# Performance work log

Hardware: AMD Instinct MI355X
Metric: run time of the kernel (lower is better)

Reference implementation:

```python
"""Hybrid decoder block: parallel multi-scale causal pooling mixer and native sparse attention (NSA),
merged by per-channel sigmoid gates (Griffin-style), followed by one output projection.

Inputs: x (BATCH, SEQ, D_MODEL) float32 plus per-layer parameters stacked over DEPTH.
Output: (BATCH, SEQ, D_MODEL) = final RMSNorm of the residual stream.
"""
import jax, jax.numpy as jnp
from jax import lax
import numpy as np

D_MODEL = 2048
BATCH = 1
SEQ = 8192
DEPTH = 1

POOL_WIDTH = D_MODEL // 2
POOL_WINDOWS = (2, 4, 8, 16)
N_POOL_GROUPS = len(POOL_WINDOWS)
POOL_GROUP = POOL_WIDTH // N_POOL_GROUPS
N_Q_HEADS = 16
N_KV_HEADS = 4
GROUP = N_Q_HEADS // N_KV_HEADS
HEAD_DIM = D_MODEL // N_Q_HEADS
NSA_WIDTH = N_Q_HEADS * HEAD_DIM
KV_WIDTH = N_KV_HEADS * HEAD_DIM
CMP_BLOCK = 32
CMP_STRIDE = 16
CMP_HIDDEN = 2 * HEAD_DIM
SEL_BLOCK = 64
N_SEL = 16
WINDOW = 512
Q_BLOCK = 128
ROPE_THETA = 10000.0
EPS = 1e-6
NEG = -1e30
FORCE = 1e6
N_BRANCHES = 2
IN_SPLITS = (POOL_WIDTH, POOL_WIDTH, NSA_WIDTH, KV_WIDTH, KV_WIDTH, KV_WIDTH, KV_WIDTH,
             KV_WIDTH, KV_WIDTH, NSA_WIDTH, 3 * N_Q_HEADS)
D_IN = sum(IN_SPLITS)


def rmsnorm(x, w):
    xf = x.astype(jnp.float32)
    y = xf * lax.rsqrt(jnp.mean(xf * xf, axis=-1, keepdims=True) + EPS)
    return (y * w.astype(jnp.float32)).astype(x.dtype)


def rope(x, pos):
    half = HEAD_DIM // 2
    inv = ROPE_THETA ** (-jnp.arange(half, dtype=jnp.float32) / half)
    ang = pos.astype(jnp.float32)[:, None] * inv[None, :]
    cos = jnp.cos(ang)[None, :, None, :]
    sin = jnp.sin(ang)[None, :, None, :]
    xf = x.astype(jnp.float32)
    x1, x2 = xf[..., :half], xf[..., half:]
    return jnp.concatenate([x1 * cos - x2 * sin, x2 * cos + x1 * sin], axis=-1).astype(x.dtype)


def pool_mixer(u, mix, scale):
    b, s, _ = u.shape
    ug = u.reshape(b, s, N_POOL_GROUPS, POOL_GROUP)
    uf = ug.astype(jnp.float32)
    c = jnp.pad(jnp.cumsum(uf, axis=1), ((0, 0), (1, 0), (0, 0), (0, 0)))
    t = np.arange(s)
    win = np.array(POOL_WINDOWS)
    lo = np.maximum(t[:, None] + 1 - win[None, :], 0)
    cnt = jnp.asarray(np.minimum(t[:, None] + 1, win[None, :]).astype(np.float32))
    c_lo = c[:, lo, np.arange(N_POOL_GROUPS)[None, :]]
    mean = (c[:, 1:] - c_lo) / cnt[None, :, :, None]
    pooled = (mean - uf).astype(u.dtype)
    z = jnp.einsum("bsgc,gcd->bsgd", pooled, mix).reshape(b, s, POOL_WIDTH)
    return z * scale


def compress(kraw, pe, w1, w2):
    s = kraw.shape[1]
    n_cmp = (s - CMP_BLOCK) // CMP_STRIDE + 1
    idx = np.arange(n_cmp)[:, None] * CMP_STRIDE + np.arange(CMP_BLOCK)[None, :]
    kb = kraw[:, idx] + pe[None, None, :, None, :]
    hdn = jax.nn.silu(jnp.einsum("bnlhd,ldf->bnhf", kb, w1))
    return jnp.einsum("bnhf,fe->bnhe", hdn, w2)


def nsa_attention(q, kc, vc, ks, vs, kw, vw, gates):
    b, s = q.shape[0], q.shape[1]
    n_cmp = kc.shape[1]
    n_blk = s // SEL_BLOCK
    n_sel = min(N_SEL, n_blk)
    scale = HEAD_DIM ** -0.5
    cmp_end = jnp.arange(n_cmp) * CMP_STRIDE + CMP_BLOCK - 1
    ratio = SEL_BLOCK // CMP_STRIDE
    sub = CMP_BLOCK // CMP_STRIDE
    sel_idx = (np.arange(n_blk)[:, None, None] * ratio + np.arange(ratio)[None, :, None]
               - np.arange(sub)[None, None, :]).reshape(n_blk, ratio * sub)
    sel_valid = jnp.asarray((sel_idx >= 0) & (sel_idx < n_cmp))
    sel_idx = np.clip(sel_idx, 0, n_cmp - 1)
    ks_blk = ks.reshape(b, n_blk, SEL_BLOCK, N_KV_HEADS, HEAD_DIM).transpose(0, 3, 1, 2, 4)
    vs_blk = vs.reshape(b, n_blk, SEL_BLOCK, N_KV_HEADS, HEAD_DIM).transpose(0, 3, 1, 2, 4)
    kw_pad = jnp.pad(kw, ((0, 0), (WINDOW, 0), (0, 0), (0, 0)))
    vw_pad = jnp.pad(vw, ((0, 0), (WINDOW, 0), (0, 0), (0, 0)))
    gather = jax.vmap(jax.vmap(lambda kt, ix: kt[ix]))
    jblk = jnp.arange(n_blk)

    def block(i):
        s0 = i * Q_BLOCK
        qb = lax.dynamic_slice_in_dim(q, s0, Q_BLOCK, axis=1)
        gb = lax.dynamic_slice_in_dim(gates, s0, Q_BLOCK, axis=1)
        tpos = s0 + jnp.arange(Q_BLOCK)
        sc = jnp.einsum("bqhgd,bnhd->bhgqn", qb, kc, preferred_element_type=jnp.float32) * scale
        cvalid = cmp_end[None, :] <= tpos[:, None]
        p_c = jnp.where(cvalid, jax.nn.softmax(jnp.where(cvalid, sc, NEG), axis=-1), 0.0)
        o_c = jnp.einsum("bhgqn,bnhe->bqhge", p_c.astype(vc.dtype), vc)
        imp_c = p_c.sum(axis=2)
        imp = jnp.where(sel_valid, imp_c[..., sel_idx], 0.0).sum(-1)
        jt = (tpos // SEL_BLOCK)[:, None]
        forced = (jblk[None, :] == 0) | (jblk[None, :] == jt) | (jblk[None, :] == jt - 1)
        imp = jnp.where(forced, FORCE, imp)
        imp = jnp.where(jblk[None, :] > jt, NEG, imp)
        _, top = lax.top_k(imp, n_sel)
        kg = gather(ks_blk, top)
        vg = gather(vs_blk, top)
        kpos = top[..., None] * SEL_BLOCK + jnp.arange(SEL_BLOCK)
        svalid = kpos <= tpos[None, None, :, None, None]
        ss = jnp.einsum("bqhgd,bhqnld->bhgqnl", qb, kg, preferred_element_type=jnp.float32) * scale
        ss = jnp.where(svalid[:, :, None], ss, NEG)
        p_s = jax.nn.softmax(ss.reshape(ss.shape[:4] + (-1,)), axis=-1).reshape(ss.shape)
        o_s = jnp.einsum("bhgqnl,bhqnle->bqhge", p_s.astype(vg.dtype), vg)
        kwb = lax.dynamic_slice_in_dim(kw_pad, s0, WINDOW + Q_BLOCK, axis=1)
        vwb = lax.dynamic_slice_in_dim(vw_pad, s0, WINDOW + Q_BLOCK, axis=1)
        wpos = s0 - WINDOW + jnp.arange(WINDOW + Q_BLOCK)
        diff = tpos[:, None] - wpos[None, :]
        wvalid = (diff >= 0) & (diff < WINDOW) & (wpos[None, :] >= 0)
        sw = jnp.einsum("bqhgd,bkhd->bhgqk", qb, kwb, preferred_element_type=jnp.float32) * scale
        p_w = jax.nn.softmax(jnp.where(wvalid, sw, NEG), axis=-1)
        o_w = jnp.einsum("bhgqk,bkhe->bqhge", p_w.astype(vwb.dtype), vwb)
        return gb[..., 0:1] * o_c + gb[..., 1:2] * o_s + gb[..., 2:3] * o_w

    out = lax.map(block, jnp.arange(s // Q_BLOCK))
    return out.transpose(1, 0, 2, 3, 4, 5).reshape(b, s, NSA_WIDTH)


def setup_inputs(seed: int = 0) -> dict:
    key = jax.random.key(seed)
    ks = jax.random.split(key, 20)
    f32 = jnp.float32
    nrm = lambda k, shape, fan: jax.random.normal(k, shape, f32) * (fan ** -0.5)
    L = DEPTH
    return {
        "x": jax.random.normal(ks[0], (BATCH, SEQ, D_MODEL), f32),
        "norm_w": 1.0 + 0.05 * jax.random.normal(ks[1], (L, D_MODEL), f32),
        "w_in": nrm(ks[2], (L, D_MODEL, D_IN), D_MODEL),
        "pool_mix": nrm(ks[3], (L, N_POOL_GROUPS, POOL_GROUP, POOL_GROUP), POOL_GROUP),
        "pool_scale": 1.0 + 0.1 * jax.random.normal(ks[4], (L, POOL_WIDTH), f32),
        "cmp_pe_k": 0.1 * jax.random.normal(ks[5], (L, CMP_BLOCK, HEAD_DIM), f32),
        "cmp_w1_k": nrm(ks[6], (L, CMP_BLOCK, HEAD_DIM, CMP_HIDDEN), CMP_BLOCK * HEAD_DIM),
        "cmp_w2_k": nrm(ks[7], (L, CMP_HIDDEN, HEAD_DIM), CMP_HIDDEN),
        "cmp_pe_v": 0.1 * jax.random.normal(ks[8], (L, CMP_BLOCK, HEAD_DIM), f32),
        "cmp_w1_v": nrm(ks[9], (L, CMP_BLOCK, HEAD_DIM, CMP_HIDDEN), CMP_BLOCK * HEAD_DIM),
        "cmp_w2_v": nrm(ks[10], (L, CMP_HIDDEN, HEAD_DIM), CMP_HIDDEN),
        "w_pool_out": nrm(ks[11], (L, POOL_WIDTH, D_MODEL), POOL_WIDTH),
        "w_nsa_out": nrm(ks[12], (L, NSA_WIDTH, D_MODEL), NSA_WIDTH),
        "w_merge": nrm(ks[13], (L, D_MODEL, N_BRANCHES * D_MODEL), D_MODEL),
        "b_merge": 0.01 * jax.random.normal(ks[14], (L, N_BRANCHES * D_MODEL), f32),
        "w_out": nrm(ks[15], (L, D_MODEL, D_MODEL), D_MODEL),
        "final_norm_w": 1.0 + 0.05 * jax.random.normal(ks[16], (D_MODEL,), f32),
    }


def reference(x, norm_w, w_in, pool_mix, pool_scale, cmp_pe_k, cmp_w1_k, cmp_w2_k,
              cmp_pe_v, cmp_w1_v, cmp_w2_v, w_pool_out, w_nsa_out, w_merge, b_merge,
              w_out, final_norm_w):
    b, s, _ = x.shape
    pos = jnp.arange(s)
    n_cmp = (s - CMP_BLOCK) // CMP_STRIDE + 1
    cmp_pos = jnp.arange(n_cmp) * CMP_STRIDE + CMP_BLOCK - 1
    split_at = np.cumsum(IN_SPLITS)[:-1].tolist()
    for layer in range(DEPTH):
        h = rmsnorm(x, norm_w[layer])
        proj = h @ w_in[layer]
        (u_pool, g_pool, q, kc_raw, vc_raw, k_sel, v_sel, k_win, v_win,
         g_nsa, g_br) = jnp.split(proj, split_at, axis=-1)
        y_pool = pool_mixer(u_pool, pool_mix[layer], pool_scale[layer]) * jax.nn.silu(g_pool)
        y_a = y_pool @ w_pool_out[layer]
        heads = lambda t, n: t.reshape(b, s, n, HEAD_DIM)
        qh = rope(heads(q, N_Q_HEADS), pos).reshape(b, s, N_KV_HEADS, GROUP, HEAD_DIM)
        kc = rope(compress(heads(kc_raw, N_KV_HEADS), cmp_pe_k[layer], cmp_w1_k[layer],
                           cmp_w2_k[layer]), cmp_pos)
        vc = compress(heads(vc_raw, N_KV_HEADS), cmp_pe_v[layer], cmp_w1_v[layer], cmp_w2_v[layer])
        ksh = rope(heads(k_sel, N_KV_HEADS), pos)
        kwh = rope(heads(k_win, N_KV_HEADS), pos)
        gates = jax.nn.sigmoid(g_br).reshape(b, s, N_KV_HEADS, GROUP, 3)
        o_nsa = nsa_attention(qh, kc, vc, ksh, heads(v_sel, N_KV_HEADS), kwh,
                              heads(v_win, N_KV_HEADS), gates)
        y_b = (o_nsa * jax.nn.silu(g_nsa)) @ w_nsa_out[layer]
        gm = jax.nn.sigmoid(h @ w_merge[layer] + b_merge[layer]).reshape(b, s, N_BRANCHES, D_MODEL)
        merged = gm[:, :, 0] * y_a + gm[:, :, 1] * y_b
        x = x + merged @ w_out[layer]
    return rmsnorm(x, final_norm_w)
```

## Files before the change

kernel.hip:

```cpp
#include <hip/hip_runtime.h>
#include <cstdio>
#include <cstdint>

#define LAS __attribute__((address_space(3)))
#define GAS __attribute__((address_space(1)))
typedef unsigned short bf16_t;
typedef short bf16x8 __attribute__((ext_vector_type(8)));
typedef short s16x4 __attribute__((ext_vector_type(4)));
typedef float f32x4 __attribute__((ext_vector_type(4)));
typedef float f32x16 __attribute__((ext_vector_type(16)));
typedef unsigned u32x4 __attribute__((ext_vector_type(4)));
typedef unsigned u32x2 __attribute__((ext_vector_type(2)));
typedef float f32x2_t __attribute__((ext_vector_type(2)));
typedef __bf16 bf16x2_t __attribute__((ext_vector_type(2)));

#ifndef EXP_QKT2
#define EXP_QKT2 0
#endif
#ifndef DUP_PHASE
#define DUP_PHASE -1
#endif
#ifndef N_LAUNCHES_PER_PHASE
#define N_LAUNCHES_PER_PHASE 0
#endif
// ... 800 lines not shown
#define st_k1 sg.k1
#define st_v0 sg.v0
#define st_v1 sg.v1
    float m_reg = st.m, l_reg = st.l;
#define SLOAD(j) do { const size_t k0_ = (size_t)(j) * 64; st_k0 = *(const bf16x8*)(Kp + (k0_ + sr) * ld + sc); st_k1 = *(const bf16x8*)(Kp + (k0_ + 32 + sr) * ld + sc); \
        if (HASV) { st_v0 = *(const bf16x8*)(Vp + (k0_ + sr) * ld + sc); st_v1 = *(const bf16x8*)(Vp + (k0_ + 32 + sr) * ld + sc); } } while (0)
#define SWRITE(kof, vof) do { *(LAS bf16x8*)(K_lds + (kof) + kws) = st_k0; *(LAS bf16x8*)(K_lds + (kof) + kws + 32 * 256) = st_k1; \
        if (HASV) { *(LAS bf16x8*)(V_lds + (vof) + vst0) = st_v0; *(LAS bf16x8*)(V_lds + (vof) + vst1) = st_v1; } } while (0)
    const bool late = HASV && wid >= 4;
    bf16x8 pa0, pa1, pa2, pa3;
    SWRITE(0, 0);
    __syncthreads();
    int kof = 0, vof = 0, vprev = 0;
    for (int idx = 0; idx < NT; ++idx) {
        const int j = j_lo + idx, kb = j * 64;
        if (idx + 1 < NT) SLOAD(j + 1);
        if (HASV && late && idx > 0) { SBAR(); VF8 vf; pv_read0(vf, vb0 + vprev); pv_tile(o, vb0 + vprev, pa0, pa1, pa2, pa3, vf); SBAR(); }
        f32x16 p0, p1; qkt(p0, p1, K_lds + kof, r32, hi, qr);
        VF8 vfe; if (HASV && !late) { SBAR(); pv_read0(vfe, vb0 + vof); SBAR(); }
#if EXP_QKT2
        asm volatile("" : "+v"(p0), "+v"(p1)); SBAR(); qkt(p0, p1, K_lds + kof, r32, hi, qr);
#endif
        if (MODE == M_C1 || MODE == M_C2) { const int nmax1 = ((t - 31) >> 4) + 1; mask_range(p0, p1, kb + 4 * hi, (unsigned)(nmax1 > 0 ? nmax1 : 0)); }
        else if (MODE == M_S) { if (j == Tq) mask_range(p0, p1, kb + 4 * hi, (unsigned)(t + 1));
                                else { const unsigned w_ = (j >> 5) == 0 ? sel.x : (j >> 5) == 1 ? sel.y : (j >> 5) == 2 ? sel.z : sel.w; mask_row(p0, p1, ((w_ >> (j & 31)) & 1u) != 0u); } }
        else { if (j == Tq || j + 8 <= Tq) mask_range(p0, p1, kb + 4 * hi - (t - 511), 512u); }
        if (MODE == M_C1) { const float pmax = rowmax32(p0, p1); const float mn = fmaxf(m_reg, pmax); const float alpha = __builtin_amdgcn_exp2f((m_reg - mn) * C2); m_reg = mn;
            const float mnL = -mn * C2;
#pragma unroll
            for (int r = 0; r < 16; ++r) { p0[r] = __builtin_amdgcn_exp2f(fmaf(p0[r], C2, mnL)); p1[r] = __builtin_amdgcn_exp2f(fmaf(p1[r], C2, mnL)); }
            l_reg = l_reg * alpha + rowsum32(p0, p1); }
        else if (MODE == M_C2) { const float mnL = -m_reg * C2;
#pragma unroll
            for (int r = 0; r < 16; ++r) { p0[r] = __builtin_amdgcn_exp2f(fmaf(p0[r], C2, mnL)) * invl; p1[r] = __builtin_amdgcn_exp2f(fmaf(p1[r], C2, mnL)) * invl; }
            if (do_imp) { LAS unsigned* imp = (LAS unsigned*)(lds + L_IMP) + ((wid & 1) * 32 + r32) * IMP_LD + 16 * j + hi;
#pragma unroll
                for (int k = 0; k < 4; ++k) {
                    { const float e_ = p0[4 * k + 3], a_ = 2.f * (p0[4 * k] + p0[4 * k + 1] + p0[4 * k + 2]) + e_;
                      LADD(imp + 2 * k, (unsigned)(a_ * 67108864.f + 0.5f)); LADD(imp + 2 * k + 1, (unsigned)(e_ * 67108864.f + 0.5f)); }
                    { const float e_ = p1[4 * k + 3], a_ = 2.f * (p1[4 * k] + p1[4 * k + 1] + p1[4 * k + 2]) + e_;
                      LADD(imp + 8 + 2 * k, (unsigned)(a_ * 67108864.f + 0.5f)); LADD(imp + 8 + 2 * k + 1, (unsigned)(e_ * 67108864.f + 0.5f)); } } }
            pack_p(p0, p1, pa0, pa1, pa2, pa3); }
        else { const float pmax = rowmax32(p0, p1); float mn, alpha;
            if (__builtin_expect(__all((pmax - m_reg) * SCALE <= THR), 1)) { mn = m_reg; alpha = 1.f; }
            else { mn = fmaxf(m_reg, pmax); alpha = __builtin_amdgcn_exp2f((m_reg - mn) * C2); m_reg = mn; }
            const float mnL = -mn * C2;
#pragma unroll
            for (int r = 0; r < 16; ++r) { p0[r] = __builtin_amdgcn_exp2f(fmaf(p0[r], C2, mnL)); p1[r] = __builtin_amdgcn_exp2f(fmaf(p1[r], C2, mnL)); }
            l_reg = l_reg * alpha + rowsum32(p0, p1);
            pack_p(p0, p1, pa0, pa1, pa2, pa3);
            if (__any(alpha < 1.f)) { if (hi == 0) al_l[r32] = alpha; asm volatile("s_waitcnt lgkmcnt(0)" ::: "memory");
#pragma unroll
                for (int d_ = 0; d_ < 4; ++d_)
#pragma unroll
                    for (int r = 0; r < 16; ++r) o[d_][r] *= al_l[crow(r, hi)]; } }
        if (HASV && !late) { SBAR(); pv_tile(o, vb0 + vof, pa0, pa1, pa2, pa3, vfe); }
        const int kn = kof ^ SHM_K, vn = (vof == 2 * SHM_V) ? 0 : vof + SHM_V;
        if (idx + 1 < NT) { SWRITE(kn, vn); }
        __syncthreads();
        vprev = vof; kof = kn; vof = vn;
    }
    if (HASV) { if (late) { SBAR(); VF8 vf; pv_read0(vf, vb0 + vprev); pv_tile(o, vb0 + vprev, pa0, pa1, pa2, pa3, vf); } __syncthreads(); }
    st.m = m_reg; st.l = l_reg;
#undef SLOAD
#undef SWRITE
#undef st_k0
#undef st_k1
#undef st_v0
#undef st_v1
}

typedef int v8i __attribute__((ext_vector_type(8)));
struct Stage8 { u32x4 k, v; };
constexpr int SHM8 = 8192;
constexpr float THR8 = 0.5f;
__device__ __forceinline__ f32x16 mfma8(v8i a, v8i b, f32x16 c) { return __builtin_amdgcn_mfma_scale_f32_32x32x64_f8f6f4(a, b, c, 0, 0, 0, 0x7F7F7F7F, 0, 0x7F7F7F7F); }
__device__ __forceinline__ int k8_off(int key, int c) { return key * 128 + ((c ^ ((key >> 1) & 7)) << 4); }
__device__ __forceinline__ int v8_off(int d, int c) { return d * 64 + ((c ^ ((d >> 2) & 3)) << 4); }
__device__ __forceinline__ void stage_load8(Stage8& sg, const unsigned char* K8h, const unsigned char* V8Th, int j) {
    const int tid = otid();
    sg.k = *(const u32x4*)(K8h + (size_t)(64 * j + (tid >> 3)) * 512 + (tid & 7) * 16); sg.v = *(const u32x4*)(V8Th + (size_t)j * 8192 + tid * 16);
}
__device__ __forceinline__ v8i ld_v8i(const LAS unsigned char* a, const LAS unsigned char* b) { const u32x4 x = *(const LAS u32x4*)a, y = *(const LAS u32x4*)b; return (v8i){(int)x.x, (int)x.y, (int)x.z, (int)x.w, (int)y.x, (int)y.y, (int)y.z, (int)y.w}; }
template <int MODE>
__device__ __forceinline__ void attn_pass8(LAS unsigned char* lds, const unsigned char* K8h, const unsigned char* V8Th, int j_lo, int j_hi, const v8i* qf, int t, int Tq, const u32x4 sel,
                                           RowState& st, f32x16* o, f32x16& ol, Stage8& sg0) {
    const int tid = otid(), wid = __builtin_amdgcn_readfirstlane(tid >> 6), lane = tid & 63, r32 = lane & 31, hi = lane >> 5;
    LAS unsigned char* V_lds = lds + L_V; LAS unsigned char* K_lds = lds + L_K;
    LAS float* wsf = (LAS float*)(lds + L_WS) + wid * 64; LAS float* al_l = wsf + 32;
    const int kws = k8_off(tid >> 3, tid & 7), vws = v8_off(tid >> 2, tid & 3);
    const int NT = j_hi - j_lo;
    float m_reg = st.m;
#define SWRITE8(SG, kof, vof) do { *(LAS u32x4*)(K_lds + (kof) + kws) = (SG).k; *(LAS u32x4*)(V_lds + (vof) + vws) = (SG).v; } while (0)
    const bool late = wid >= 4;
    v8i pa; Stage8 sg1;
    const v8i ones = {0x38383838, 0x38383838, 0x38383838, 0x38383838, 0x38383838, 0x38383838, 0x38383838, 0x38383838};
    SWRITE8(sg0, 0, 0);
    __syncthreads();
    if (NT > 1) stage_load8(sg1, K8h, V8Th, j_lo + 1);
    int kof = 0, vof = 0, vprev = 0;
#define PV8(vo) do { const LAS unsigned char* vb_ = V_lds + (vo);                                                                      \
        _Pragma("unroll") for (int d0 = 0; d0 < 4; ++d0) { const int d_ = d0 * 32 + r32;                                               \
            o[d0] = mfma8(pa, ld_v8i(vb_ + v8_off(d_, 2 * hi), vb_ + v8_off(d_, 2 * hi + 1)), o[d0]); }                                \
        ol = mfma8(pa, ones, ol); } while (0)
#define TILE8(idx, SGL, SGW) do { const int j = j_lo + (idx), kb = j * 64;                                                               \
        if ((idx) + 2 < NT) stage_load8(SGL, K8h, V8Th, j + 2);                                                                        \
        if (late && (idx) > 0) { SBAR(); PV8(vprev); SBAR(); }                                                                         \
        f32x16 p0 = f32x16{}, p1 = f32x16{};                                                                                           \
        { const LAS unsigned char* kb_ = K_lds + kof;                                                                                  \
          _Pragma("unroll") for (int ks = 0; ks < 2; ++ks) {                                                                           \
              p0 = mfma8(ld_v8i(kb_ + k8_off(r32, 4 * ks + 2 * hi), kb_ + k8_off(r32, 4 * ks + 2 * hi + 1)), qf[ks], p0);               \
              p1 = mfma8(ld_v8i(kb_ + k8_off(32 + r32, 4 * ks + 2 * hi), kb_ + k8_off(32 + r32, 4 * ks + 2 * hi + 1)), qf[ks], p1); } } \
        bool rowkeep = true;                                                                                                           \
        if (MODE == M_S) { if (j == Tq) mask_range(p0, p1, kb + 4 * hi, (unsigned)(t + 1));                                             \
                           else { const unsigned w_ = (j >> 5) == 0 ? sel.x : (j >> 5) == 1 ? sel.y : (j >> 5) == 2 ? sel.z : sel.w; rowkeep = ((w_ >> (j & 31)) & 1u) != 0u; } } \
        else { if (j == Tq || j + 8 <= Tq) mask_range(p0, p1, kb + 4 * hi - (t - 511), 512u); }                                          \
        { float pmax = rowmax32(p0, p1); if (MODE == M_S) pmax = rowkeep ? pmax : -__builtin_inff(); float mn, alpha;                  \
          if (__builtin_expect(__all((pmax - m_reg) * SCALE <= THR8), 1)) { mn = m_reg; alpha = 1.f; }                                 \
          else { mn = fmaxf(m_reg, pmax); alpha = __builtin_amdgcn_exp2f((m_reg - mn) * C2); m_reg = mn; }                             \
          float mnL = 8.0f - mn * C2;                                                                                                  \
          if (MODE == M_S) mnL = rowkeep ? mnL : -__builtin_inff();                                                                    \
          _Pragma("unroll") for (int r = 0; r < 16; ++r) { p0[r] = __builtin_amdgcn_exp2f(fmaf(p0[r], C2, mnL)); p1[r] = __builtin_amdgcn_exp2f(fmaf(p1[r], C2, mnL)); } \
          _Pragma("unroll") for (int q = 0; q < 4; ++q) { pa[q] = (int)cvt4_fp8(p0[4 * q], p0[4 * q + 1], p0[4 * q + 2], p0[4 * q + 3]); pa[4 + q] = (int)cvt4_fp8(p1[4 * q], p1[4 * q + 1], p1[4 * q + 2], p1[4 * q + 3]); } \
          if (__any(alpha < 1.f)) { if (hi == 0) al_l[r32] = alpha; asm volatile("s_waitcnt lgkmcnt(0)" ::: "memory");                 \
              _Pragma("unroll") for (int r = 0; r < 16; ++r) { const float a_ = al_l[crow(r, hi)]; o[0][r] *= a_; o[1][r] *= a_; o[2][r] *= a_; o[3][r] *= a_; ol[r] *= a_; } } } \
        if (!late) { SBAR(); PV8(vof); }                                                                                               \
        const int kn = kof ^ SHM8, vn = (vof == 2 * SHM8) ? 0 : vof + SHM8;                                                            \
        if ((idx) + 1 < NT) { SWRITE8(SGW, kn, vn); }                                                                                  \
        __syncthreads();                                                                                                               \
        vprev = vof; kof = kn; vof = vn; } while (0)
    int idx = 0;
    for (; idx + 1 < NT; idx += 2) { TILE8(idx, sg0, sg1); TILE8(idx + 1, sg1, sg0); }
    if (idx < NT) TILE8(idx, sg0, sg1);
    if (late) { SBAR(); PV8(vprev); }
    __syncthreads();
    st.m = m_reg;
#undef TILE8
#undef PV8
#undef SWRITE8
}

template <int MODE, bool USE_OL>
__device__ __forceinline__ void branch_out(LAS unsigned char* lds, const f32x16* o, float rowscale, bf16_t* onsa_w, const bf16_t* gn_w, const f32x16 ol, unsigned char* onsa8_w = nullptr) {
    const int tid = otid(), wid = __builtin_amdgcn_readfirstlane(tid >> 6), lane = tid & 63, r32 = lane & 31, hi = lane >> 5;
    LAS float* li_l = (LAS float*)(lds + L_WS) + wid * 64;
    if (hi == 0) li_l[r32] = rowscale; asm volatile("s_waitcnt lgkmcnt(0)" ::: "memory");
    LAS unsigned* stg = (LAS unsigned*)(lds + wid * 8192);
#pragma unroll
    for (int r = 0; r < 16; ++r) { const int orow = crow(r, hi); float sc = li_l[orow]; if (USE_OL) sc = ol[r] > 0.f ? sc * __builtin_amdgcn_rcpf(ol[r]) : 0.f;
#pragma unroll
        for (int d0 = 0; d0 < 4; ++d0) { const float v = o[d0][r] * sc; const float vn = dpp_x1f(v);
            if ((r32 & 1) == 0) stg[orow * 64 + d0 * 16 + (r32 >> 1)] = cvtpk(v, vn); } }
    asm volatile("s_waitcnt lgkmcnt(0)" ::: "memory");
    u32x4 val[8], prev[8], gq[8];
#pragma unroll
    for (int i = 0; i < 8; ++i) val[i] = *(const LAS u32x4*)(stg + (i * 4 + (lane >> 4)) * 64 + (lane & 15) * 4);
    int rb = lane >> 4; asm volatile("" : "+v"(rb));
    bf16_t* gp_ = onsa_w + (size_t)rb * 2048 + (lane & 15) * 8; const bf16_t* gg_ = gn_w + (size_t)rb * 2048 + (lane & 15) * 8;
    unsigned char* o8_ = onsa8_w + (size_t)rb * 2048 + (lane & 15) * 8;
    if (MODE >= 1) {
#pragma unroll
        for (int i = 0; i < 8; ++i) prev[i] = *(const u32x4*)(gp_ + (size_t)i * 4 * 2048); }
    if (MODE == 2) {
#pragma unroll
        for (int i = 0; i < 8; ++i) gq[i] = *(const u32x4*)(gg_ + (size_t)i * 4 * 2048); }
#pragma unroll
    for (int i = 0; i < 8; ++i) { u32x4 w = val[i];
        if (MODE >= 1) { f32x4 a0, a1, b0, b1; unpack8(val[i], a0, a1); unpack8(prev[i], b0, b1); a0 = a0 + b0; a1 = a1 + b1;
            if (MODE == 2) { f32x4 g0, g1; unpack8(gq[i], g0, g1); a0 = a0 * g0; a1 = a1 * g1; }
            w = pack8(a0, a1); }
        if (MODE == 2) { f32x4 a0, a1; unpack8(w, a0, a1); u32x2 w8; w8.x = cvt4_fp8(sat8(a0[0] * ONSA_SCALE), sat8(a0[1] * ONSA_SCALE), sat8(a0[2] * ONSA_SCALE), sat8(a0[3] * ONSA_SCALE));
            w8.y = cvt4_fp8(sat8(a1[0] * ONSA_SCALE), sat8(a1[1] * ONSA_SCALE), sat8(a1[2] * ONSA_SCALE), sat8(a1[3] * ONSA_SCALE)); *(u32x2*)(o8_ + (size_t)i * 4 * 2048) = w8; }
        else *(u32x4*)(gp_ + (size_t)i * 4 * 2048) = w; }
    __syncthreads();
}

__device__ __forceinline__ void attn_unit(LAS unsigned char* lds, unsigned char* ws, int h, int Tq) {
    const int tid = otid(), wid = __builtin_amdgcn_readfirstlane(tid >> 6), lane = tid & 63, r32 = lane & 31, hi = lane >> 5;
    const int g = wid >> 1, tl = (wid & 1) * 32 + r32, t = Tq * 64 + tl, hq = 4 * h + g;
    const bf16_t* Q = (const bf16_t*)(ws + WS_Q); const bf16_t* GBR = (const bf16_t*)(ws + WS_GBR);
    bf16_t* onsa_w = (bf16_t*)(ws + WS_ONSA) + (size_t)(Tq * 64 + (wid & 1) * 32) * 2048 + hq * 128; const bf16_t* gn_w = (const bf16_t*)(ws + WS_GN) + (size_t)(Tq * 64 + (wid & 1) * 32) * 2048 + hq * 128;
    bf16x8 qr[8];
#pragma unroll
    for (int d0 = 0; d0 < 8; ++d0) qr[d0] = *(const bf16x8*)(Q + (size_t)t * 2048 + hq * 128 + d0 * 16 + hi * 8);
    const float g_c = bf2f(GBR[(size_t)t * 256 + hq * 3 + 0]), g_s = bf2f(GBR[(size_t)t * 256 + hq * 3 + 1]), g_w = bf2f(GBR[(size_t)t * 256 + hq * 3 + 2]);
    const bool big = Tq >= 16;
    LAS unsigned* IMP = (LAS unsigned*)(lds + L_IMP);
    if (big) { for (int i = tid; i < 64 * IMP_LD; i += 512) IMP[i] = 0u; }
    const u32x4 nosel = {0u, 0u, 0u, 0u};
    f32x16 o[4]; Stage sg;
    {
        const bf16_t* Kc = (const bf16_t*)(ws + WS_KC) + (size_t)h * 512 * 128; const bf16_t* Vc = (const bf16_t*)(ws + WS_VC) + (size_t)h * 512 * 128;
        const int ntc = ((4 * Tq + 2) >> 6) + 1;
        RowState stc{-1e30f, 0.f};
        stage_load(sg, Kc, Vc, 128, 0, false);
        attn_pass<M_C1>(lds, Kc, Vc, 128, 0, ntc, qr, t, Tq, nosel, stc, 0.f, o, false, sg);
        stage_load(sg, Kc, Vc, 128, 0, true);
        const float invl = stc.l > 0.f ? 1.0f / stc.l : 0.f;
#pragma unroll
        for (int d = 0; d < 4; ++d) o[d] = f32x16{};
        attn_pass<M_C2>(lds, Kc, Vc, 128, 0, ntc, qr, t, Tq, nosel, stc, invl, o, big, sg);
        branch_out<0, false>(lds, o, g_c, onsa_w, gn_w, f32x16{});
    }
    {
        LAS unsigned short* SELM = (LAS unsigned short*)(lds + L_SELM);
        int tok = tid >> 3, sub = tid & 7; asm volatile("" : "+v"(tok), "+v"(sub));
        unsigned bits = 0u;
        if (big) {
            unsigned kv[16];
#pragma unroll
            for (int e = 0; e < 16; ++e) { const int j = sub * 16 + e; const unsigned v = IMP[tok * IMP_LD + j]; kv[e] = (j >= 1 && j <= Tq - 2) ? v + 1u : 0u; }
            for (int round = 0; round < 13; ++round) {
                unsigned bv = kv[0]; int bj = 0;
#pragma unroll
                for (int e = 1; e < 16; ++e) { const bool gt = kv[e] > bv; bv = gt ? kv[e] : bv; bj = gt ? e : bj; }
                bj += sub * 16;
#pragma unroll
                for (int st_ = 0; st_ < 3; ++st_) { const unsigned ov = st_ == 0 ? dpp_x1(bv) : st_ == 1 ? dpp_x2(bv) : dpp_m8(bv); const int oj = (int)(st_ == 0 ? dpp_x1((unsigned)bj) : st_ == 1 ? dpp_x2((unsigned)bj) : dpp_m8((unsigned)bj));
                    const bool take = (ov > bv) || (ov == bv && oj < bj); bv = take ? ov : bv; bj = take ? oj : bj; }
                const int we = (bv != 0u && (bj >> 4) == sub) ? (bj & 15) : -1;
#pragma unroll
                for (int e = 0; e < 16; ++e) { const bool hit = (we == e); bits |= hit ? (1u << e) : 0u; kv[e] = hit ? 0u : kv[e]; }
            }
#pragma unroll
            for (int e = 0; e < 16; ++e) { const int j = sub * 16 + e; if (j == 0 || j == Tq - 1 || j == Tq) bits |= 1u << e; }
        } else {
#pragma unroll
            for (int e = 0; e < 16; ++e) { const int j = sub * 16 + e; if (j <= Tq) bits |= 1u << e; }
        }
        SELM[tok * 8 + sub] = (unsigned short)bits;
        __syncthreads();
    }
    const u32x4 sel = *(const LAS u32x4*)(lds + L_SELM + tl * 16);
    v8i qf[2];
    { const unsigned char* q8 = ws + WS_Q8 + (size_t)t * 2048 + hq * 128 + 32 * hi;
#pragma unroll
      for (int ks = 0; ks < 2; ++ks) { const u32x4 x = *(const u32x4*)(q8 + 64 * ks), y = *(const u32x4*)(q8 + 64 * ks + 16); qf[ks] = (v8i){(int)x.x, (int)x.y, (int)x.z, (int)x.w, (int)y.x, (int)y.y, (int)y.z, (int)y.w}; } }
    const unsigned char* K8S = ws + WS_K8S + h * 128; const unsigned char* V8TS = ws + WS_V8TS + (size_t)h * 128 * 8192;
    const unsigned char* K8W = ws + WS_K8W + h * 128; const unsigned char* V8TW = ws + WS_V8TW + (size_t)h * 128 * 8192;
    Stage8 s8;
    {
        RowState sts{-1e30f, 0.f};
#pragma unroll
        for (int d = 0; d < 4; ++d) o[d] = f32x16{};
        f32x16 ol = f32x16{};
        stage_load8(s8, K8S, V8TS, 0);
        attn_pass8<M_S>(lds, K8S, V8TS, 0, Tq + 1, qf, t, Tq, sel, sts, o, ol, s8);
        stage_load8(s8, K8W, V8TW, Tq >= 8 ? Tq - 8 : 0);
        branch_out<1, true>(lds, o, g_s, onsa_w, gn_w, ol);
    }
    {
        RowState stw{-1e30f, 0.f};
#pragma unroll
        for (int d = 0; d < 4; ++d) o[d] = f32x16{};
        f32x16 ol = f32x16{};
        attn_pass8<M_W>(lds, K8W, V8TW, Tq >= 8 ? Tq - 8 : 0, Tq + 1, qf, t, Tq, sel, stw, o, ol, s8);
        branch_out<2, true>(lds, o, g_w, onsa_w, gn_w, ol, ws + WS_ONSA8 + (size_t)(Tq * 64 + (wid & 1) * 32) * 2048 + hq * 128);
    }
}
#undef KSWZ
#undef SBAR
}

constexpr int NPHASE = 8;
__global__ void __launch_bounds__(NWAVES * 64, 2) mega_fwd(Args args) {
    extern __shared__ __attribute__((aligned(16))) unsigned char lds[];
    Frame F;
    F.lds = (LAS unsigned char*)lds;
    F.tid = threadIdx.x; F.lane = F.tid & 63; F.wave = __builtin_amdgcn_readfirstlane(F.tid >> 6);
    F.G = gridDim.x; { const int bx = blockIdx.x; F.vcu = (F.G % 8 == 0) ? (bx % 8) * (F.G / 8) + bx / 8 : bx; }
    volatile LAS unsigned* MISC = (volatile LAS unsigned*)(F.lds + MISC_OFF);
    unsigned char* ws = args.ws;
    for (int u = F.tid; u < (LDS_BYTES - LDSCTL_OFF) / 4; u += NWAVES * 64) ((LAS unsigned*)(F.lds + LDSCTL_OFF))[u] = 0u;
    __syncthreads();
    XcdBarrier bar; bar.bar = (unsigned*)(ws + WS_CTL) + CW_BAR; bar.x = 0; bar.st = nullptr;
#if !N_LAUNCHES_PER_PHASE
    bar = xcd_barrier_post((unsigned*)(ws + WS_CTL) + CW_BAR, MISC + 8);
#endif
    const int lo = args.ph_lo, hi = args.ph_hi;
#define IN(k) (lo <= (k) && (k) < hi && (F.tid = otid(), F.lane = F.tid & 63, true))
#define SEAM(k) do { if (IN(k) && IN((k) + 1)) xcd_barrier(bar); } while (0)
    bf16_t* const GM = (bf16_t*)args.out;

    for (int rep_ = 0; rep_ < (DUP_PHASE == 0 ? 2 : 1); ++rep_) if (IN(0)) { if (rep_) xcd_barrier(bar); p0_prologue(F, args); } SEAM(0);
    for (int rep_ = 0; rep_ < (DUP_PHASE == 1 ? 2 : 1); ++rep_) if (IN(1)) { if (rep_) xcd_barrier(bar);
        pg8::Gemm g{(const bf16_t*)(ws + WS_H), (const bf16_t*)(ws + WS_WCAT), 2048, 2048, 2048};
        pg8::StaticOrder So; So.init(S, NCAT, F.G, (int)blockIdx.x);
        EpiInProj E{ws, GM, args.in[14], 0};
        pg8::AddrAffine AD{(size_t)256 * 2048 * 2, (size_t)256 * 2048 * 2};
        pg8::gemm_phase<EpiInProj, true>(F.lds, g, So, E, AD);
        {
            pg8::Gemm g8{(const bf16_t*)(ws + WS_H8), (const bf16_t*)(ws + WS_W8), 1024, 1024, 1024};
            pg8::StaticOrder S8; S8.init(S, 4096, F.G, (int)blockIdx.x);
            EpiInProj E8{ws, GM, args.in[14], 37};
            pg8::AddrAffine AD8{(size_t)256 * 1024 * 2, (size_t)256 * 1024 * 2};
            pg8::gemm_phase<EpiInProj, true, pg8::AddrAffine, true>(F.lds, g8, S8, E8, AD8);
        }
        { const int nun = (So.nwg + F.G - 1) / F.G, full = So.nwg - (nun - 1) * F.G;
          const int base = full < F.G ? full : 0; if ((int)blockIdx.x >= base) p1_late_weights(F, args, ((int)blockIdx.x - base) * NWAVES + F.wave, (F.G - base) * NWAVES); }
    } SEAM(1);
    for (int rep_ = 0; rep_ < (DUP_PHASE == 2 ? 2 : 1); ++rep_) if (IN(2)) { if (rep_) xcd_barrier(bar);
        pg8::Gemm g{(const bf16_t*)(ws + WS_KCR), (const bf16_t*)(ws + WS_W1KT), 2048, 4096, 4096 / NSPLIT};
        pg8::StaticOrder So; So.init(16 * 256, NSPLIT * 256, F.G, (int)blockIdx.x);
        EpiSlab E{(float*)(ws + WS_SLAB)};
        pg8::AddrCmp AD{(4096 / NSPLIT) / 64};
        pg8::gemm_phase<EpiSlab, false>(F.lds, g, So, E, AD);
        { const int base = F.G > So.nwg ? So.nwg : 0; if ((int)blockIdx.x >= base) { p2_ypool(F, ws, args.in[4], ((int)blockIdx.x - base) * NWAVES + F.wave, (F.G - base) * NWAVES); p2_vt8(F, ws, ((int)blockIdx.x - base) * NWAVES + F.wave, (F.G - base) * NWAVES); } }
        if (blockIdx.x == F.G - 1) { const float* b1p = (const float*)(ws + WS_B1P); float* b1 = (float*)(ws + WS_B1); const int t = F.tid; float s = 0.f;
            for (int c = 0; c < 64; ++c) s += b1p[((t >> 8) * 64 + c) * 256 + (t & 255)];
            b1[t] = s; }
    } SEAM(2);
    for (int rep_ = 0; rep_ < (DUP_PHASE == 3 ? 2 : 1); ++rep_) if (IN(3)) { if (rep_) xcd_barrier(bar);
        p3_compress2(F, ws, (int)blockIdx.x, F.G);
    } SEAM(3);
    for (int rep_ = 0; rep_ < (DUP_PHASE == 5 ? 2 : 1); ++rep_) if (IN(5)) { if (rep_) xcd_barrier(bar);
        for (int p = F.vcu; p < 256; p += F.G) {
#pragma unroll 1
            for (int i = 0; i < 2; ++i) { const int h = p >> 6, x = p & 63; nsa::attn_unit(F.lds, ws, h, i ? x : 127 - x); } }
    } SEAM(5);
    for (int rep_ = 0; rep_ < (DUP_PHASE == 6 ? 2 : 1); ++rep_) if (IN(6)) { if (rep_) xcd_barrier(bar);
        pg8::Gemm ga{(const bf16_t*)(ws + WS_H + 16 * MiB), (const bf16_t*)(ws + WS_WPOT), 1024, 1024, 1024};
        pg8::Gemm gb{(const bf16_t*)(ws + WS_ONSA8), (const bf16_t*)(ws + WS_WNOT), 1024, 1024, 1024};
        pg8::StaticOrder So; So.init(S, 2048, F.G, (int)blockIdx.x);
        EpiYaYb E{EpiYa{(bf16_t*)(ws + WS_YAG), GM}, EpiYb{(bf16_t*)(ws + WS_H), (const bf16_t*)(ws + WS_YAG), GM, 1.0f / (ONSA_SCALE * WNO_SCALE)}};
        pg8::gemm_phase2<EpiYaYb>(F.lds, ga, gb, So, E);
    } SEAM(6);
    for (int rep_ = 0; rep_ < (DUP_PHASE == 7 ? 2 : 1); ++rep_) if (IN(7)) { if (rep_) xcd_barrier(bar);
        pg8::Gemm g{(const bf16_t*)(ws + WS_H), (const bf16_t*)(ws + WS_WOT), 2048, 2048, 2048}; pg8::AddrAffine AD{(size_t)256 * 2048 * 2, (size_t)256 * 2048 * 2};
        pg8::StaticOrder So; So.init(S, 2048, F.G, (int)blockIdx.x);
        EpiOut E{args.out, args.in[0], (float*)(ws + WS_SSQ), args.in[16], (unsigned*)(ws + WS_CTL), F.lds};
        pg8::gemm_phase<EpiOut, true>(F.lds, g, So, E, AD);
    }
#undef IN
#undef SEAM
}

extern "C" void kernel_launch(void* const* d_in, const int* in_sizes, int n_in, void* d_out, int out_size, void* d_ws, size_t ws_size, hipStream_t stream) {
    static int grid = 0;
    if (grid == 0) {
        if (n_in != 17 || in_sizes[0] != S * DM || out_size != S * DM || ws_size < WS_END) { fprintf(stderr, "kernel_launch: unexpected shapes (n_in %d, in0 %d, out %d, ws %zu); nothing launched\n", n_in, n_in > 0 ? in_sizes[0] : -1, out_size, ws_size); grid = -1; return; }
// ... 19 lines not shown
```

Before: 964.1 us.

## Process fp8 sparse/window attention KV tiles in pairs with register row sums

```diff
diff --git a/kernel.hip b/kernel.hip
--- a/kernel.hip
+++ b/kernel.hip
@@ -906,60 +906,93 @@
     sg.k = *(const u32x4*)(K8h + (size_t)(64 * j + (tid >> 3)) * 512 + (tid & 7) * 16); sg.v = *(const u32x4*)(V8Th + (size_t)j * 8192 + tid * 16);
 }
 __device__ __forceinline__ v8i ld_v8i(const LAS unsigned char* a, const LAS unsigned char* b) { const u32x4 x = *(const LAS u32x4*)a, y = *(const LAS u32x4*)b; return (v8i){(int)x.x, (int)x.y, (int)x.z, (int)x.w, (int)y.x, (int)y.y, (int)y.z, (int)y.w}; }
+struct Stage8x2 { u32x4 ka, va, kb, vb; };
+__device__ __forceinline__ void stage_load8x2(Stage8x2& sg, const unsigned char* K8h, const unsigned char* V8Th, int ja, bool hasb) {
+    const int tid = otid();
+    sg.ka = *(const u32x4*)(K8h + (size_t)(64 * ja + (tid >> 3)) * 512 + (tid & 7) * 16); sg.va = *(const u32x4*)(V8Th + (size_t)ja * 8192 + tid * 16);
+    if (hasb) { sg.kb = *(const u32x4*)(K8h + (size_t)(64 * (ja + 1) + (tid >> 3)) * 512 + (tid & 7) * 16); sg.vb = *(const u32x4*)(V8Th + (size_t)(ja + 1) * 8192 + tid * 16); }
+}
 template <int MODE>
 __device__ __forceinline__ void attn_pass8(LAS unsigned char* lds, const unsigned char* K8h, const unsigned char* V8Th, int j_lo, int j_hi, const v8i* qf, int t, int Tq, const u32x4 sel,
-                                           RowState& st, f32x16* o, f32x16& ol, Stage8& sg0) {
+                                           RowState& st, f32x16* o, Stage8x2& sg0) {
     const int tid = otid(), wid = __builtin_amdgcn_readfirstlane(tid >> 6), lane = tid & 63, r32 = lane & 31, hi = lane >> 5;
     LAS unsigned char* V_lds = lds + L_V; LAS unsigned char* K_lds = lds + L_K;
     LAS float* wsf = (LAS float*)(lds + L_WS) + wid * 64; LAS float* al_l = wsf + 32;
     const int kws = k8_off(tid >> 3, tid & 7), vws = v8_off(tid >> 2, tid & 3);
-    const int NT = j_hi - j_lo;
-    float m_reg = st.m;
-#define SWRITE8(SG, kof, vof) do { *(LAS u32x4*)(K_lds + (kof) + kws) = (SG).k; *(LAS u32x4*)(V_lds + (vof) + vws) = (SG).v; } while (0)
+    const int NT = j_hi - j_lo, NS = (NT + 1) >> 1;
+    float m_reg = st.m, l_reg = st.l;
+#define SWRITE8(SG, kof, vof, hasb) do { *(LAS u32x4*)(K_lds + (kof) + kws) = (SG).ka; *(LAS u32x4*)(V_lds + (vof) + vws) = (SG).va; \
+        if (hasb) { *(LAS u32x4*)(K_lds + (kof) + SHM8 + kws) = (SG).kb; *(LAS u32x4*)(V_lds + (vof) + SHM8 + vws) = (SG).vb; } } while (0)
     const bool late = wid >= 4;
-    v8i pa; Stage8 sg1;
-    const v8i ones = {0x38383838, 0x38383838, 0x38383838, 0x38383838, 0x38383838, 0x38383838, 0x38383838, 0x38383838};
-    SWRITE8(sg0, 0, 0);
+    v8i paa, pab;
+    SWRITE8(sg0, 0, 0, NT > 1);
     __syncthreads();
-    if (NT > 1) stage_load8(sg1, K8h, V8Th, j_lo + 1);
-    int kof = 0, vof = 0, vprev = 0;
-#define PV8(vo) do { const LAS unsigned char* vb_ = V_lds + (vo);                                                                      \
+    int kof = 0, vof = 0, vprev = 0; bool bprev = false;
+#define PV8(vo, pa) do { const LAS unsigned char* vb_ = V_lds + (vo);                                                                  \
         _Pragma("unroll") for (int d0 = 0; d0 < 4; ++d0) { const int d_ = d0 * 32 + r32;                                               \
-            o[d0] = mfma8(pa, ld_v8i(vb_ + v8_off(d_, 2 * hi), vb_ + v8_off(d_, 2 * hi + 1)), o[d0]); }                                \
-        ol = mfma8(pa, ones, ol); } while (0)
-#define TILE8(idx, SGL, SGW) do { const int j = j_lo + (idx), kb = j * 64;                                                               \
-        if ((idx) + 2 < NT) stage_load8(SGL, K8h, V8Th, j + 2);                                                                        \
-        if (late && (idx) > 0) { SBAR(); PV8(vprev); SBAR(); }                                                                         \
-        f32x16 p0 = f32x16{}, p1 = f32x16{};                                                                                           \
-        { const LAS unsigned char* kb_ = K_lds + kof;                                                                                  \
-          _Pragma("unroll") for (int ks = 0; ks < 2; ++ks) {                                                                           \
-              p0 = mfma8(ld_v8i(kb_ + k8_off(r32, 4 * ks + 2 * hi), kb_ + k8_off(r32, 4 * ks + 2 * hi + 1)), qf[ks], p0);               \
-              p1 = mfma8(ld_v8i(kb_ + k8_off(32 + r32, 4 * ks + 2 * hi), kb_ + k8_off(32 + r32, 4 * ks + 2 * hi + 1)), qf[ks], p1); } } \
-        bool rowkeep = true;                                                                                                           \
-        if (MODE == M_S) { if (j == Tq) mask_range(p0, p1, kb + 4 * hi, (unsigned)(t + 1));                                             \
-                           else { const unsigned w_ = (j >> 5) == 0 ? sel.x : (j >> 5) == 1 ? sel.y : (j >> 5) == 2 ? sel.z : sel.w; rowkeep = ((w_ >> (j & 31)) & 1u) != 0u; } } \
-        else { if (j == Tq || j + 8 <= Tq) mask_range(p0, p1, kb + 4 * hi - (t - 511), 512u); }                                          \
-        { float pmax = rowmax32(p0, p1); if (MODE == M_S) pmax = rowkeep ? pmax : -__builtin_inff(); float mn, alpha;                  \
-          if (__builtin_expect(__all((pmax - m_reg) * SCALE <= THR8), 1)) { mn = m_reg; alpha = 1.f; }                                 \
-          else { mn = fmaxf(m_reg, pmax); alpha = __builtin_amdgcn_exp2f((m_reg - mn) * C2); m_reg = mn; }                             \
-          float mnL = 8.0f - mn * C2;                                                                                                  \
-          if (MODE == M_S) mnL = rowkeep ? mnL : -__builtin_inff();                                                                    \
-          _Pragma("unroll") for (int r = 0; r < 16; ++r) { p0[r] = __builtin_amdgcn_exp2f(fmaf(p0[r], C2, mnL)); p1[r] = __builtin_amdgcn_exp2f(fmaf(p1[r], C2, mnL)); } \
-          _Pragma("unroll") for (int q = 0; q < 4; ++q) { pa[q] = (int)cvt4_fp8(p0[4 * q], p0[4 * q + 1], p0[4 * q + 2], p0[4 * q + 3]); pa[4 + q] = (int)cvt4_fp8(p1[4 * q], p1[4 * q + 1], p1[4 * q + 2], p1[4 * q + 3]); } \
-          if (__any(alpha < 1.f)) { if (hi == 0) al_l[r32] = alpha; asm volatile("s_waitcnt lgkmcnt(0)" ::: "memory");                 \
-              _Pragma("unroll") for (int r = 0; r < 16; ++r) { const float a_ = al_l[crow(r, hi)]; o[0][r] *= a_; o[1][r] *= a_; o[2][r] *= a_; o[3][r] *= a_; ol[r] *= a_; } } } \
-        if (!late) { SBAR(); PV8(vof); }                                                                                               \
-        const int kn = kof ^ SHM8, vn = (vof == 2 * SHM8) ? 0 : vof + SHM8;                                                            \
-        if ((idx) + 1 < NT) { SWRITE8(SGW, kn, vn); }                                                                                  \
+            o[d0] = mfma8(pa, ld_v8i(vb_ + v8_off(d_, 2 * hi), vb_ + v8_off(d_, 2 * hi + 1)), o[d0]); } } while (0)
+#define QK8(P0, P1, ko) do { const LAS unsigned char* kb_ = K_lds + (ko); P0 = f32x16{}; P1 = f32x16{};                                  \
+        _Pragma("unroll") for (int ks = 0; ks < 2; ++ks) {                                                                             \
+            P0 = mfma8(ld_v8i(kb_ + k8_off(r32, 4 * ks + 2 * hi), kb_ + k8_off(r32, 4 * ks + 2 * hi + 1)), qf[ks], P0);                 \
+            P1 = mfma8(ld_v8i(kb_ + k8_off(32 + r32, 4 * ks + 2 * hi), kb_ + k8_off(32 + r32, 4 * ks + 2 * hi + 1)), qf[ks], P1); } } while (0)
+#define SOFT8(P0, P1, jt, PA) do { const int j_ = (jt), kb = j_ * 64; bool rowkeep = true;                                               \
+        if (MODE == M_S) { if (j_ == Tq) mask_range(P0, P1, kb + 4 * hi, (unsigned)(t + 1));                                            \
+                           else { const unsigned w_ = (j_ >> 5) == 0 ? sel.x : (j_ >> 5) == 1 ? sel.y : (j_ >> 5) == 2 ? sel.z : sel.w; rowkeep = ((w_ >> (j_ & 31)) & 1u) != 0u; } } \
+        else { if (j_ == Tq || j_ + 8 <= Tq) mask_range(P0, P1, kb + 4 * hi - (t - 511), 512u); }                                        \
+        float pmax = rowmax32(P0, P1); if (MODE == M_S) pmax = rowkeep ? pmax : -__builtin_inff(); float mn, alpha;                    \
+        if (__builtin_expect(__all((pmax - m_reg) * SCALE <= THR8), 1)) { mn = m_reg; alpha = 1.f; }                                   \
+        else { mn = fmaxf(m_reg, pmax); alpha = __builtin_amdgcn_exp2f((m_reg - mn) * C2); m_reg = mn; }                               \
+        float mnL = 8.0f - mn * C2;                                                                                                    \
+        if (MODE == M_S) mnL = rowkeep ? mnL : -__builtin_inff();                                                                      \
+        _Pragma("unroll") for (int r = 0; r < 16; ++r) { P0[r] = __builtin_amdgcn_exp2f(fmaf(P0[r], C2, mnL)); P1[r] = __builtin_amdgcn_exp2f(fmaf(P1[r], C2, mnL)); } \
+        l_reg = l_reg * alpha + rowsum32(P0, P1);                                                                                      \
+        _Pragma("unroll") for (int q = 0; q < 4; ++q) { PA[q] = (int)cvt4_fp8(P0[4 * q], P0[4 * q + 1], P0[4 * q + 2], P0[4 * q + 3]); PA[4 + q] = (int)cvt4_fp8(P1[4 * q], P1[4 * q + 1], P1[4 * q + 2], P1[4 * q + 3]); } \
+        if (__any(alpha < 1.f)) { if (hi == 0) al_l[r32] = alpha; asm volatile("s_waitcnt lgkmcnt(0)" ::: "memory");                   \
+            _Pragma("unroll") for (int r = 0; r < 16; ++r) { const float a_ = al_l[crow(r, hi)]; o[0][r] *= a_; o[1][r] *= a_; o[2][r] *= a_; o[3][r] *= a_; } } } while (0)
+#define SUPER8(sidx, SGL, SGW) do { const int ja = j_lo + 2 * (sidx); const bool hasb = ja + 1 < j_hi;                                    \
+        if ((sidx) + 1 < NS) stage_load8x2(SGL, K8h, V8Th, ja + 2, ja + 3 < j_hi);                                                     \
+        if (late && (sidx) > 0) { SBAR(); PV8(vprev, paa); if (bprev) PV8(vprev + SHM8, pab); SBAR(); }                                 \
+        f32x16 p0a, p1a, p0b, p1b;                                                                                                     \
+        QK8(p0a, p1a, kof); SBAR(); if (hasb) QK8(p0b, p1b, kof + SHM8);                                                               \
+        SBAR();                                                                                                                        \
+        if (!hasb) { SOFT8(p0a, p1a, ja, paa); }                                                                                        \
+        else {                       \
+            SOFT8_2(); }                                                                                                               \
+        if (!late) { SBAR(); PV8(vof, paa); if (hasb) PV8(vof + SHM8, pab); }                                                          \
+        const int kn = kof ^ (2 * SHM8), vn = (vof == 4 * SHM8) ? 0 : vof + 2 * SHM8;                                                  \
+        if ((sidx) + 1 < NS) { SWRITE8(SGW, kn, vn, ja + 3 < j_hi); }                                                                  \
         __syncthreads();                                                                                                               \
-        vprev = vof; kof = kn; vof = vn; } while (0)
-    int idx = 0;
-    for (; idx + 1 < NT; idx += 2) { TILE8(idx, sg0, sg1); TILE8(idx + 1, sg1, sg0); }
-    if (idx < NT) TILE8(idx, sg0, sg1);
-    if (late) { SBAR(); PV8(vprev); }
+        vprev = vof; bprev = hasb; kof = kn; vof = vn; } while (0)
+#define SOFT8_2() do { const int kba = ja * 64, kbb = kba + 64; bool keepa = true, keepb = true;                                         \
+        if (MODE == M_S) { const unsigned wa_ = (ja >> 5) == 0 ? sel.x : (ja >> 5) == 1 ? sel.y : (ja >> 5) == 2 ? sel.z : sel.w; const int jb = ja + 1;                         \
+                           const unsigned wb_ = (jb >> 5) == 0 ? sel.x : (jb >> 5) == 1 ? sel.y : (jb >> 5) == 2 ? sel.z : sel.w;                                                \
+                           if (ja == Tq) mask_range(p0a, p1a, kba + 4 * hi, (unsigned)(t + 1)); else keepa = ((wa_ >> (ja & 31)) & 1u) != 0u;                                      \
+                           if (jb == Tq) mask_range(p0b, p1b, kbb + 4 * hi, (unsigned)(t + 1)); else keepb = ((wb_ >> (jb & 31)) & 1u) != 0u; }                                    \
+        else { if (ja == Tq || ja + 8 <= Tq) mask_range(p0a, p1a, kba + 4 * hi - (t - 511), 512u);                                        \
+               if (ja + 1 == Tq || ja + 9 <= Tq) mask_range(p0b, p1b, kbb + 4 * hi - (t - 511), 512u); }                                  \
+        float pma = rowmax32(p0a, p1a), pmb = rowmax32(p0b, p1b);                                                                      \
+        if (MODE == M_S) { pma = keepa ? pma : -__builtin_inff(); pmb = keepb ? pmb : -__builtin_inff(); }                             \
+        const float pmax = fmaxf(pma, pmb); float mn, alpha;                                                                           \
+        if (__builtin_expect(__all((pmax - m_reg) * SCALE <= THR8), 1)) { mn = m_reg; alpha = 1.f; }                                   \
+        else { mn = fmaxf(m_reg, pmax); alpha = __builtin_amdgcn_exp2f((m_reg - mn) * C2); m_reg = mn; }                               \
+        const float mnL0 = 8.0f - mn * C2; float mnLa = mnL0, mnLb = mnL0;                                                             \
+        if (MODE == M_S) { mnLa = keepa ? mnL0 : -__builtin_inff(); mnLb = keepb ? mnL0 : -__builtin_inff(); }                         \
+        _Pragma("unroll") for (int r = 0; r < 16; ++r) { p0a[r] = __builtin_amdgcn_exp2f(fmaf(p0a[r], C2, mnLa)); p1a[r] = __builtin_amdgcn_exp2f(fmaf(p1a[r], C2, mnLa)); } \
+        l_reg = l_reg * alpha + rowsum32(p0a, p1a);                                                                                    \
+        _Pragma("unroll") for (int q = 0; q < 4; ++q) { paa[q] = (int)cvt4_fp8(p0a[4 * q], p0a[4 * q + 1], p0a[4 * q + 2], p0a[4 * q + 3]); paa[4 + q] = (int)cvt4_fp8(p1a[4 * q], p1a[4 * q + 1], p1a[4 * q + 2], p1a[4 * q + 3]); } \
+        _Pragma("unroll") for (int r = 0; r < 16; ++r) { p0b[r] = __builtin_amdgcn_exp2f(fmaf(p0b[r], C2, mnLb)); p1b[r] = __builtin_amdgcn_exp2f(fmaf(p1b[r], C2, mnLb)); } \
+        l_reg += rowsum32(p0b, p1b);                                                                                                   \
+        _Pragma("unroll") for (int q = 0; q < 4; ++q) { pab[q] = (int)cvt4_fp8(p0b[4 * q], p0b[4 * q + 1], p0b[4 * q + 2], p0b[4 * q + 3]); pab[4 + q] = (int)cvt4_fp8(p1b[4 * q], p1b[4 * q + 1], p1b[4 * q + 2], p1b[4 * q + 3]); } \
+        if (__any(alpha < 1.f)) { if (hi == 0) al_l[r32] = alpha; asm volatile("s_waitcnt lgkmcnt(0)" ::: "memory");                   \
+            _Pragma("unroll") for (int r = 0; r < 16; ++r) { const float a_ = al_l[crow(r, hi)]; o[0][r] *= a_; o[1][r] *= a_; o[2][r] *= a_; o[3][r] *= a_; } } } while (0)
+    for (int sidx = 0; sidx < NS; ++sidx) SUPER8(sidx, sg0, sg0);
+    if (late) { SBAR(); PV8(vprev, paa); if (bprev) PV8(vprev + SHM8, pab); }
     __syncthreads();
-    st.m = m_reg;
-#undef TILE8
+    st.m = m_reg; st.l = l_reg;
+#undef SUPER8
+#undef SOFT8_2
+#undef SOFT8
+#undef QK8
 #undef PV8
 #undef SWRITE8
 }
@@ -1007,7 +1040,7 @@
     bf16x8 qr[8];
 #pragma unroll
     for (int d0 = 0; d0 < 8; ++d0) qr[d0] = *(const bf16x8*)(Q + (size_t)t * 2048 + hq * 128 + d0 * 16 + hi * 8);
-    const float g_c = bf2f(GBR[(size_t)t * 256 + hq * 3 + 0]), g_s = bf2f(GBR[(size_t)t * 256 + hq * 3 + 1]), g_w = bf2f(GBR[(size_t)t * 256 + hq * 3 + 2]);
+    const float g_c = bf2f(GBR[(size_t)t * 256 + hq * 3 + 0]);
     const bool big = Tq >= 16;
     LAS unsigned* IMP = (LAS unsigned*)(lds + L_IMP);
     if (big) { for (int i = tid; i < 64 * IMP_LD; i += 512) IMP[i] = 0u; }
@@ -1062,24 +1095,24 @@
       for (int ks = 0; ks < 2; ++ks) { const u32x4 x = *(const u32x4*)(q8 + 64 * ks), y = *(const u32x4*)(q8 + 64 * ks + 16); qf[ks] = (v8i){(int)x.x, (int)x.y, (int)x.z, (int)x.w, (int)y.x, (int)y.y, (int)y.z, (int)y.w}; } }
     const unsigned char* K8S = ws + WS_K8S + h * 128; const unsigned char* V8TS = ws + WS_V8TS + (size_t)h * 128 * 8192;
     const unsigned char* K8W = ws + WS_K8W + h * 128; const unsigned char* V8TW = ws + WS_V8TW + (size_t)h * 128 * 8192;
-    Stage8 s8;
+    Stage8x2 s8;
     {
         RowState sts{-1e30f, 0.f};
 #pragma unroll
         for (int d = 0; d < 4; ++d) o[d] = f32x16{};
-        f32x16 ol = f32x16{};
-        stage_load8(s8, K8S, V8TS, 0);
-        attn_pass8<M_S>(lds, K8S, V8TS, 0, Tq + 1, qf, t, Tq, sel, sts, o, ol, s8);
-        stage_load8(s8, K8W, V8TW, Tq >= 8 ? Tq - 8 : 0);
-        branch_out<1, true>(lds, o, g_s, onsa_w, gn_w, ol);
+        stage_load8x2(s8, K8S, V8TS, 0, Tq + 1 > 1);
+        attn_pass8<M_S>(lds, K8S, V8TS, 0, Tq + 1, qf, t, Tq, sel, sts, o, s8);
+        stage_load8x2(s8, K8W, V8TW, Tq >= 8 ? Tq - 8 : 0, Tq >= 1);
+        const float g_s = bf2f(GBR[(size_t)t * 256 + hq * 3 + 1]);
+        branch_out<1, false>(lds, o, sts.l > 0.f ? g_s / sts.l : 0.f, onsa_w, gn_w, f32x16{});
     }
     {
         RowState stw{-1e30f, 0.f};
 #pragma unroll
         for (int d = 0; d < 4; ++d) o[d] = f32x16{};
-        f32x16 ol = f32x16{};
-        attn_pass8<M_W>(lds, K8W, V8TW, Tq >= 8 ? Tq - 8 : 0, Tq + 1, qf, t, Tq, sel, stw, o, ol, s8);
-        branch_out<2, true>(lds, o, g_w, onsa_w, gn_w, ol, ws + WS_ONSA8 + (size_t)(Tq * 64 + (wid & 1) * 32) * 2048 + hq * 128);
+        attn_pass8<M_W>(lds, K8W, V8TW, Tq >= 8 ? Tq - 8 : 0, Tq + 1, qf, t, Tq, sel, stw, o, s8);
+        const float g_w = bf2f(GBR[(size_t)t * 256 + hq * 3 + 2]);
+        branch_out<2, false>(lds, o, stw.l > 0.f ? g_w / stw.l : 0.f, onsa_w, gn_w, f32x16{}, ws + WS_ONSA8 + (size_t)(Tq * 64 + (wid & 1) * 32) * 2048 + hq * 128);
     }
 }
 #undef KSWZ
```

Result: no change. 957.0 us (-0.7%).
